# Optimization experiments

Hardware: AMD Instinct MI355X
Metric: run time of the kernel (lower is better)

Reference implementation:

```python
"""One inference step of a hybrid decoder layer stack (Hymba-style parallel head groups).

Each layer: RMSNorm -> single combined input projection whose columns are partitioned
between two parallel head groups reading the same normalised input:
  A) Griffin RG-LRU recurrent group (12 heads x 128): gelu gate branch * RG-LRU(conv4(x_a))
  B) short gated convolution group (8 channel groups x 128): B * conv3(C * v)
Each group output gets a per-head RMSNorm; the outputs are concatenated and sent through
ONE output projection, added to the residual. Then RMSNorm -> gated MLP whose gate branch
passes a causal depthwise width-3 convolution before GeLU (ConvFFN), residual add.
A final RMSNorm closes the trunk. 16 learned meta tokens are prepended to prompt sequences.

Inputs:
  x_prompt        (BATCH, SEQ, D_MODEL)
  x_sample        (DEC_BATCH, DEC_SEQ, D_MODEL)
  state_lru_h     (DEPTH, DEC_BATCH, D_A)              RG-LRU hidden state
  state_lru_conv  (DEPTH, DEC_BATCH, CONV_A-1, D_A)    last 3 pre-conv rows of RG-LRU branch
  state_sconv     (DEPTH, DEC_BATCH, CONV_B-1, D_B)    last 2 rows of C*v (short-conv input)
  state_ffn_conv  (DEPTH, DEC_BATCH, CONV_F-1, D_FF)   last 2 up-projected gate rows of ConvFFN
  meta_tokens     (N_META, D_MODEL)
  per-layer weights stacked on a leading DEPTH axis, g_final (D_MODEL,)

Output tuple:
  y_prompt            (BATCH, SEQ, D_MODEL)
  y_sample            (DEC_BATCH, DEC_SEQ, D_MODEL)
  new_p_lru_h         (DEPTH, BATCH, D_A)
  new_p_lru_conv      (DEPTH, BATCH, CONV_A-1, D_A)
  new_p_sconv         (DEPTH, BATCH, CONV_B-1, D_B)
  new_p_ffn_conv      (DEPTH, BATCH, CONV_F-1, D_FF)
  new_s_lru_h         (DEPTH, DEC_BATCH, D_A)
  new_s_lru_conv      (DEPTH, DEC_BATCH, CONV_A-1, D_A)
  new_s_sconv         (DEPTH, DEC_BATCH, CONV_B-1, D_B)
  new_s_ffn_conv      (DEPTH, DEC_BATCH, CONV_F-1, D_FF)
"""
import jax, jax.numpy as jnp
from jax import lax

D_MODEL = 2048
BATCH = 4
SEQ = 2048
DEPTH = 1
DEC_BATCH = 128
DEC_SEQ = 8

N_META = 16
D_A = 1536
LRU_BLOCK = 128
N_LRU_BLOCKS = D_A // LRU_BLOCK
CONV_A = 4
LRU_C = 8.0
D_B = 1024
N_SC_GROUPS = 8
CONV_B = 3
D_MIX = D_A + D_B
D_IN = 2 * D_A + 3 * D_B
D_FF = 3 * D_MODEL
CONV_F = 3
EPS = 1e-6


def rmsnorm(x, g):
    xf = x.astype(jnp.float32)
    ms = jnp.mean(xf * xf, axis=-1, keepdims=True)
    return (xf * lax.rsqrt(ms + EPS) * g.astype(jnp.float32)).astype(x.dtype)


def group_rmsnorm(y, g, n_groups):
    shp = y.shape
    yf = y.astype(jnp.float32).reshape(shp[:-1] + (n_groups, shp[-1] // n_groups))
    ms = jnp.mean(yf * yf, axis=-1, keepdims=True)
    yn = (yf * lax.rsqrt(ms + EPS)).reshape(shp)
    return (yn * g.astype(jnp.float32)).astype(y.dtype)


def causal_dwconv(x, buf, w):
    width = w.shape[0]
    t_len = x.shape[1]
    xp = jnp.concatenate([buf.astype(x.dtype), x], axis=1)
    w = w.astype(x.dtype)
    y = xp[:, 0:t_len] * w[0]
    for k in range(1, width):
        y = y + xp[:, k:k + t_len] * w[k]
    return y, xp[:, t_len:]


def rg_lru(x, h0, w_gate_a, b_gate_a, w_gate_x, b_gate_x, lam):
    bsz, t_len, _ = x.shape
    xf = x.astype(jnp.float32)
    xb = xf.reshape(bsz, t_len, N_LRU_BLOCKS, LRU_BLOCK)
    r = jax.nn.sigmoid(jnp.einsum("btnk,nkj->btnj", xb, w_gate_a.astype(jnp.float32)).reshape(bsz, t_len, D_A)
                       + b_gate_a.astype(jnp.float32))
    i = jax.nn.sigmoid(jnp.einsum("btnk,nkj->btnj", xb, w_gate_x.astype(jnp.float32)).reshape(bsz, t_len, D_A)
                       + b_gate_x.astype(jnp.float32))
    log_a = -LRU_C * r * jax.nn.softplus(-lam.astype(jnp.float32))
    a = jnp.exp(log_a)
    u = jnp.sqrt(-jnp.expm1(2.0 * log_a)) * (i * xf)

    def step(h, au):
        a_t, u_t = au
        h = a_t * h + u_t
        return h, h

    h_last, hs = lax.scan(step, h0.astype(jnp.float32),
                          (jnp.swapaxes(a, 0, 1), jnp.swapaxes(u, 0, 1)))
    return jnp.swapaxes(hs, 0, 1), h_last


def hybrid_layer(x, st_h, st_rconv, st_sconv, st_fconv,
                 g_mix, w_in, conv_a_w, conv_a_b, w_gate_a, b_gate_a, w_gate_x, b_gate_x,
                 lru_lambda, conv_b_w, g_out_a, g_out_b, w_o, g_ffn, w_up, conv_f_w,
                 conv_f_b, w_down):
    xn = rmsnorm(x, g_mix)
    z = jnp.einsum("btd,de->bte", xn, w_in)
    xa, ga, gb, gc, vb = jnp.split(z, [D_A, 2 * D_A, 2 * D_A + D_B, 2 * D_A + 2 * D_B], axis=-1)
    xa_c, new_rconv = causal_dwconv(xa, st_rconv, conv_a_w)
    xa_c = xa_c + conv_a_b
    hs, new_h = rg_lru(xa_c, st_h, w_gate_a, b_gate_a, w_gate_x, b_gate_x, lru_lambda)
    y_a = jax.nn.gelu(ga) * hs.astype(x.dtype)
    u = gc * vb
    uc, new_sconv = causal_dwconv(u, st_sconv, conv_b_w)
    y_b = gb * uc
    y_mix = jnp.concatenate([group_rmsnorm(y_a, g_out_a, N_LRU_BLOCKS),
                             group_rmsnorm(y_b, g_out_b, N_SC_GROUPS)], axis=-1)
    x = x + jnp.einsum("bte,ed->btd", y_mix, w_o)
    xn2 = rmsnorm(x, g_ffn)
    up = jnp.einsum("btd,df->btf", xn2, w_up)
    gate, val = jnp.split(up, [D_FF], axis=-1)
    gate_c, new_fconv = causal_dwconv(gate, st_fconv, conv_f_w)
    hid = jax.nn.gelu(gate_c + conv_f_b) * val
    x = x + jnp.einsum("btf,fd->btd", hid, w_down)
    return x, new_h, new_rconv, new_sconv, new_fconv


def setup_inputs(seed: int = 0) -> dict:
    key = jax.random.key(seed)
    ks = jax.random.split(key, 32)
    f32 = jnp.float32
    L = DEPTH

    def nrm(k, shape, scale):
        return jax.random.normal(k, shape, f32) * scale

    a0 = jax.random.uniform(ks[15], (L, D_A), f32, 0.9, 0.999)
    return {
        "x_prompt": nrm(ks[0], (BATCH, SEQ, D_MODEL), 1.0),
        "x_sample": nrm(ks[1], (DEC_BATCH, DEC_SEQ, D_MODEL), 1.0),
        "state_lru_h": nrm(ks[2], (L, DEC_BATCH, D_A), 0.5),
        "state_lru_conv": nrm(ks[3], (L, DEC_BATCH, CONV_A - 1, D_A), 1.0),
        "state_sconv": nrm(ks[4], (L, DEC_BATCH, CONV_B - 1, D_B), 1.0),
        "state_ffn_conv": nrm(ks[5], (L, DEC_BATCH, CONV_F - 1, D_FF), 1.0),
        "meta_tokens": nrm(ks[6], (N_META, D_MODEL), 1.0),
        "g_mix": 1.0 + nrm(ks[7], (L, D_MODEL), 0.02),
        "w_in": nrm(ks[8], (L, D_MODEL, D_IN), D_MODEL ** -0.5),
        "conv_a_w": nrm(ks[9], (L, CONV_A, D_A), CONV_A ** -0.5),
        "conv_a_b": nrm(ks[10], (L, D_A), 0.02),
        "w_gate_a": nrm(ks[11], (L, N_LRU_BLOCKS, LRU_BLOCK, LRU_BLOCK), LRU_BLOCK ** -0.5),
        "b_gate_a": nrm(ks[12], (L, D_A), 0.02),
        "w_gate_x": nrm(ks[13], (L, N_LRU_BLOCKS, LRU_BLOCK, LRU_BLOCK), LRU_BLOCK ** -0.5),
        "b_gate_x": nrm(ks[14], (L, D_A), 0.02),
        "lru_lambda": jnp.log(a0) - jnp.log1p(-a0),
        "conv_b_w": nrm(ks[16], (L, CONV_B, D_B), CONV_B ** -0.5),
        "g_out_a": 1.0 + nrm(ks[17], (L, D_A), 0.02),
        "g_out_b": 1.0 + nrm(ks[18], (L, D_B), 0.02),
        "w_o": nrm(ks[19], (L, D_MIX, D_MODEL), D_MIX ** -0.5),
        "g_ffn": 1.0 + nrm(ks[20], (L, D_MODEL), 0.02),
        "w_up": nrm(ks[21], (L, D_MODEL, 2 * D_FF), D_MODEL ** -0.5),
        "conv_f_w": nrm(ks[22], (L, CONV_F, D_FF), CONV_F ** -0.5),
        "conv_f_b": nrm(ks[23], (L, D_FF), 0.02),
        "w_down": nrm(ks[24], (L, D_FF, D_MODEL), D_FF ** -0.5),
        "g_final": 1.0 + nrm(ks[25], (D_MODEL,), 0.02),
    }


def reference(x_prompt, x_sample, state_lru_h, state_lru_conv, state_sconv, state_ffn_conv,
              meta_tokens, g_mix, w_in, conv_a_w, conv_a_b, w_gate_a, b_gate_a, w_gate_x,
              b_gate_x, lru_lambda, conv_b_w, g_out_a, g_out_b, w_o, g_ffn, w_up, conv_f_w,
              conv_f_b, w_down, g_final):
    dt = x_prompt.dtype
    meta = jnp.broadcast_to(meta_tokens.astype(dt)[None], (BATCH, N_META, D_MODEL))
    xp = jnp.concatenate([meta, x_prompt], axis=1)
    xs = x_sample
    zero_h = jnp.zeros((BATCH, D_A), jnp.float32)
    zero_rconv = jnp.zeros((BATCH, CONV_A - 1, D_A), dt)
    zero_sconv = jnp.zeros((BATCH, CONV_B - 1, D_B), dt)
    zero_fconv = jnp.zeros((BATCH, CONV_F - 1, D_FF), dt)

    p_h, p_rc, p_sc, p_fc = [], [], [], []
    s_h, s_rc, s_sc, s_fc = [], [], [], []
    for l in range(DEPTH):
        lw = (g_mix[l], w_in[l], conv_a_w[l], conv_a_b[l], w_gate_a[l], b_gate_a[l],
              w_gate_x[l], b_gate_x[l], lru_lambda[l], conv_b_w[l], g_out_a[l], g_out_b[l],
              w_o[l], g_ffn[l], w_up[l], conv_f_w[l], conv_f_b[l], w_down[l])
        xp, h1, rc1, sc1, fc1 = hybrid_layer(xp, zero_h, zero_rconv, zero_sconv, zero_fconv, *lw)
        xs, h2, rc2, sc2, fc2 = hybrid_layer(xs, state_lru_h[l], state_lru_conv[l],
                                             state_sconv[l], state_ffn_conv[l], *lw)
        p_h.append(h1); p_rc.append(rc1); p_sc.append(sc1); p_fc.append(fc1)
        s_h.append(h2); s_rc.append(rc2); s_sc.append(sc2); s_fc.append(fc2)

    y_prompt = rmsnorm(xp, g_final)[:, N_META:]
    y_sample = rmsnorm(xs, g_final)
    return (y_prompt, y_sample,
            jnp.stack(p_h), jnp.stack(p_rc), jnp.stack(p_sc), jnp.stack(p_fc),
            jnp.stack(s_h), jnp.stack(s_rc), jnp.stack(s_sc), jnp.stack(s_fc))
```

## Files before the change

### kernel.hip

```cpp
#include <hip/hip_runtime.h>
#include <cstdio>

#ifndef REP_MASK
#define REP_MASK 0x00
#endif
#ifndef MK_N_LAUNCHES
#define MK_N_LAUNCHES 1
#endif

#define LAS __attribute__((address_space(3)))
#define CAS __attribute__((address_space(4)))
typedef unsigned short bf16_t;
typedef short bf16x8 __attribute__((ext_vector_type(8)));
typedef float f32x4 __attribute__((ext_vector_type(4)));
typedef unsigned u32x4 __attribute__((ext_vector_type(4)));
typedef unsigned u32x2 __attribute__((ext_vector_type(2)));

constexpr int D = 2048, NMETA = 16, SEQ = 2048, TP = SEQ + NMETA, NB = 4, MPR = NB * TP;
constexpr int NS = 128, TS = 8, MSR = NS * TS, M = MPR + MSR;
constexpr int MP = 9472;
constexpr int DA = 1536, DB = 1024, DIN = 6144, DMIX = 2560, DFF = 6144, NH = 12;
constexpr float EPS = 1e-6f;
constexpr int NCH = 33;
constexpr size_t O_YP = 0, O_YS = O_YP + (size_t)NB * SEQ * D, O_PH = O_YS + (size_t)MSR * D, O_PRC = O_PH + NB * DA,
// ... 339 lines not shown
            for (int m = 0; m < 4; ++m) {
                const int r = u.pm * 256 + ai * 128 + wr * 64 + m * 16 + fr;
                const float* yd = y_row_ptr(out, r); const float* ys = (yd ? yd : out) + col0;
#pragma unroll
                for (int bj = 0; bj < 2; ++bj) { xv[m][bj][0] = *(const f32x4*)(ys + bj * 128); xv[m][bj][1] = *(const f32x4*)(ys + bj * 128 + 4); }
            }
#pragma unroll
            for (int m = 0; m < 4; ++m) {
                if (!((gmask >> (ai * 4 + m)) & 1u)) continue;
                const int r = u.pm * 256 + ai * 128 + wr * 64 + m * 16 + fr;
                float* yd = y_row_ptr(out, r);
                if (yd) {
#pragma unroll
                    for (int bj = 0; bj < 2; ++bj) {
                        const int c = col0 + bj * 128;
                        *(f32x4*)(yd + c) = acc[ai][bj][m][0] + xv[m][bj][0]; *(f32x4*)(yd + c + 4) = acc[ai][bj][m][1] + xv[m][bj][1];
                    }
                }
            }
        }
    }
};
struct EpiFFN {
    static constexpr bool SPLIT = false;
    const float *cw, *cb, *st_fc; bf16_t* hid; float* out; const LAS float* rstab;
    __device__ __forceinline__ void operator()(Acc& acc, const pg8::Unit& u, int wr, int wc, int fr, int fq) const {
        asm volatile("" : "+v"(fr), "+v"(fq));
        const int gbase = 252 * u.pm - 2 + 126 * wr;
        const int f0 = 128 * u.pn + 32 * wc + 8 * fq;
        const f32x4 w0a = *(const f32x4*)(cw + f0), w0b = *(const f32x4*)(cw + f0 + 4);
        const f32x4 w1a = *(const f32x4*)(cw + DFF + f0), w1b = *(const f32x4*)(cw + DFF + f0 + 4);
        const f32x4 w2a = *(const f32x4*)(cw + 2 * DFF + f0), w2b = *(const f32x4*)(cw + 2 * DFF + f0 + 4);
        const f32x4 bba = *(const f32x4*)(cb + f0), bbb = *(const f32x4*)(cb + f0 + 4);
        const LAS float* rt = rstab + u.idx * 256 + wr * 128 + fr;
#pragma unroll
        for (int ai = 0; ai < 2; ++ai)
#pragma unroll
            for (int m = 0; m < 4; ++m) {
                const float rs = rt[64 * ai + 16 * m];
#pragma unroll
                for (int bj = 0; bj < 2; ++bj)
#pragma unroll
                    for (int n = 0; n < 2; ++n) acc[ai][bj][m][n] *= rs;
            }
        const bool has_samples = 252 * u.pm + 252 > MPR;
#pragma unroll
        for (int ai = 0; ai < 2; ++ai)
#pragma unroll
            for (int m = 0; m < 4; ++m) {
                const int j = 64 * ai + 16 * m + fr, r = gbase + j;
                const bool valid = (j >= 2) && (r < M);
                const f32x4 c0 = acc[ai][0][m][0], c1 = acc[ai][0][m][1];
                const int pai = (m == 0) ? (ai == 0 ? 0 : ai - 1) : ai, pm_ = (m == 0) ? (ai == 0 ? 0 : 3) : m - 1;
                const f32x4 q0 = acc[pai][0][pm_][0], q1 = acc[pai][0][pm_][1];
                f32x4 p1a, p1b, p2a, p2b;
#pragma unroll
                for (int e = 0; e < 4; ++e) {
                    p1a[e] = dppf<0x111>(dppf<0x121>(0.f, q0[e]), c0[e]); p1b[e] = dppf<0x111>(dppf<0x121>(0.f, q1[e]), c1[e]);
                    p2a[e] = dppf<0x112>(dppf<0x122>(0.f, q0[e]), c0[e]); p2b[e] = dppf<0x112>(dppf<0x122>(0.f, q1[e]), c1[e]);
                }
                int is_s, seq, t; row_decode(valid ? r : 0, is_s, seq, t);
                if (!has_samples) {
                    const f32x4 zz = (f32x4){0.f, 0.f, 0.f, 0.f};
                    if (t == 0) { p1a = zz; p1b = zz; }
                    if (t < 2) { p2a = zz; p2b = zz; }
                } else if (valid && t < 2) {
                    f32x4 s0a = (f32x4){0.f, 0.f, 0.f, 0.f}, s0b = s0a, s1a = s0a, s1b = s0a;
                    if (is_s) { const float* sp = st_fc + (size_t)seq * 2 * DFF + f0; s0a = *(const f32x4*)sp; s0b = *(const f32x4*)(sp + 4); s1a = *(const f32x4*)(sp + DFF); s1b = *(const f32x4*)(sp + DFF + 4); }
                    if (t == 0) { p1a = s1a; p1b = s1b; p2a = s0a; p2b = s0b; } else { p2a = s1a; p2b = s1b; }
                }
                const f32x4 ga = w0a * p2a + w1a * p1a + w2a * c0 + bba, gb = w0b * p2b + w1b * p1b + w2b * c1 + bbb;
                const f32x4 va = acc[ai][1][m][0], vb = acc[ai][1][m][1];
                if (valid) {
                    u32x4 w;
                    w.x = cvt_pk_bf16(gelu_tanh(ga[0]) * va[0], gelu_tanh(ga[1]) * va[1]); w.y = cvt_pk_bf16(gelu_tanh(ga[2]) * va[2], gelu_tanh(ga[3]) * va[3]);
                    w.z = cvt_pk_bf16(gelu_tanh(gb[0]) * vb[0], gelu_tanh(gb[1]) * vb[1]); w.w = cvt_pk_bf16(gelu_tanh(gb[2]) * vb[2], gelu_tanh(gb[3]) * vb[3]);
                    *(u32x4*)(hid + (size_t)r * DFF + f0) = w;
                    const int T = is_s ? TS : TP;
                    if (t >= T - 2) { float* so = out + (is_s ? O_SFC : O_PFC) + ((size_t)seq * 2 + (t - (T - 2))) * DFF + f0; *(f32x4*)so = c0; *(f32x4*)(so + 4) = c1; }
                }
                if (m & 1) __builtin_amdgcn_sched_barrier(0);
            }
    }
};
__device__ __forceinline__ void ffn_rstd_table(const float* ssq, LAS float* tab, const pg8::StaticOrder& S) {
    const int tid = opaque_tid(), q = tid >> 1, half = tid & 1;
    pg8::Unit u;
    for (int i = 0; S.next(i, u); ++i) {
        int r = 252 * u.pm - 2 + 126 * (q >> 7) + (q & 127); r = r < 0 ? 0 : (r >= M ? M - 1 : r);
        const float* sp = ssq + (size_t)r * 32 + 16 * half;
        const f32x4 a = *(const f32x4*)sp, b = *(const f32x4*)(sp + 4), c = *(const f32x4*)(sp + 8), d = *(const f32x4*)(sp + 12);
        float sm = (((a[0] + a[1]) + (a[2] + a[3])) + ((b[0] + b[1]) + (b[2] + b[3]))) + (((c[0] + c[1]) + (c[2] + c[3])) + ((d[0] + d[1]) + (d[2] + d[3])));
        sm += __shfl_xor(sm, 1);
        if (half == 0) tab[i * 256 + q] = __builtin_amdgcn_rsqf(sm * (1.0f / D) + EPS);
    }
}

struct EpiProbe {
    static constexpr bool SPLIT = false;
    bf16_t* hid;
    __device__ __forceinline__ void operator()(const Acc& acc, const pg8::Unit& u, int wr, int wc, int fr, int fq) const {
        asm volatile("" : "+v"(fr), "+v"(fq));
        const int gbase = 252 * u.pm - 2 + 126 * wr, f0 = 128 * u.pn + 32 * wc + 8 * fq;
#pragma unroll
        for (int ai = 0; ai < 2; ++ai)
#pragma unroll
            for (int m = 0; m < 4; ++m) {
                const int j = 64 * ai + 16 * m + fr, r = gbase + j;
                if (j >= 2 && r < M) { const f32x4 a = acc[ai][0][m][0] + acc[ai][1][m][0], b = acc[ai][0][m][1] + acc[ai][1][m][1];
                    u32x4 w; w.x = cvt_pk_bf16(a[0], a[1]); w.y = cvt_pk_bf16(a[2], a[3]); w.z = cvt_pk_bf16(b[0], b[1]); w.w = cvt_pk_bf16(b[2], b[3]);
                    *(u32x4*)(hid + (size_t)r * DFF + f0) = w; }
            }
    }
};

__device__ __forceinline__ int invperm32(int q) { return 16 * ((q >> 2) & 1) + 4 * (q >> 3) + (q & 3); }
__device__ __forceinline__ void p0_transpose_item(const float* W, int K, int N, const float* kscale, bf16_t* WT, int mode, LAS float* scr, int item, int lane) {
    const int nblk = N / 32, kb = item / nblk, nb = item % nblk, k0 = 64 * kb, n0 = 32 * nb;
    float v[32];
    const float* src = W + (size_t)(k0 + (lane >> 5)) * N + n0 + (lane & 31);
#pragma unroll
    for (int i = 0; i < 32; ++i) v[i] = src[(size_t)(2 * i) * N];
#pragma unroll
    for (int i = 0; i < 32; ++i) scr[(2 * i + (lane >> 5)) * 33 + (lane & 31)] = v[i];
    asm volatile("s_waitcnt lgkmcnt(0)" ::: "memory");
    int rbase = n0;
    if (mode == 1) { const int bj = n0 >= DFF ? 1 : 0, f = n0 - bj * DFF; rbase = 256 * (f >> 7) + 128 * bj + (f & 96); }
    const int c = lane & 7;
    f32x4 ks0 = (f32x4){1.f, 1.f, 1.f, 1.f}, ks1 = ks0;
    if (kscale) { ks0 = *(const f32x4*)(kscale + k0 + 8 * c); ks1 = *(const f32x4*)(kscale + k0 + 8 * c + 4); }
#pragma unroll
    for (int j = 0; j < 4; ++j) { const int n = (lane >> 3) + 8 * j; const LAS float* sp = scr + (8 * c) * 33 + n;
        u32x4 o; o.x = cvt_pk_bf16(sp[0 * 33] * ks0[0], sp[1 * 33] * ks0[1]); o.y = cvt_pk_bf16(sp[2 * 33] * ks0[2], sp[3 * 33] * ks0[3]);
        o.z = cvt_pk_bf16(sp[4 * 33] * ks1[0], sp[5 * 33] * ks1[1]); o.w = cvt_pk_bf16(sp[6 * 33] * ks1[2], sp[7 * 33] * ks1[3]);
        *(u32x4*)(WT + (size_t)(rbase + (mode == 2 ? n : invperm32(n))) * K + k0 + 8 * c) = o; }
    asm volatile("s_waitcnt lgkmcnt(0)" ::: "memory");
}
constexpr int I_IN = (D / 64) * (DIN / 32), I_O = (DMIX / 64) * (D / 32), I_UP = (D / 64) * (2 * DFF / 32), I_DN = (DFF / 64) * (D / 32), I_G = 2 * NH * 8;
constexpr int IT_O = I_IN, IT_UP = IT_O + I_O, IT_DN = IT_UP + I_UP, IT_G = IT_DN + I_DN, IT_END = IT_G + I_G;
__device__ __forceinline__ void convert_items(PRef p, LAS unsigned char* lds, int rank, int nwaves, int lo, int hi) {
    const int tid_ = opaque_tid(), lane = tid_ & 63, wave = tid_ >> 6;
    unsigned char* ws = p.ws;
    LAS float* scr = (LAS float*)(lds + wave * 16384);
    for (int it = lo + rank; it < hi; it += nwaves) {
        int r = it;
        if (r < I_IN) { p0_transpose_item(p.w_in, D, DIN, p.g_mix, (bf16_t*)(ws + WS_WIN), 0, scr, r, lane); continue; } r -= I_IN;
        if (r < I_O) { p0_transpose_item(p.w_o, DMIX, D, nullptr, (bf16_t*)(ws + WS_WO), 0, scr, r, lane); continue; } r -= I_O;
        if (r < I_UP) { p0_transpose_item(p.w_up, D, 2 * DFF, p.g_ffn, (bf16_t*)(ws + WS_WUP), 1, scr, r, lane); continue; } r -= I_UP;
        if (r < I_DN) { p0_transpose_item(p.w_down, DFF, D, nullptr, (bf16_t*)(ws + WS_WDN), 0, scr, r, lane); continue; } r -= I_DN;
        { const int mat = r >> 3, sub = r & 7, gsel = mat / NH, n = mat % NH;
          p0_transpose_item((gsel ? p.w_gate_x : p.w_gate_a) + (size_t)n * 128 * 128, 128, 128, nullptr, (bf16_t*)(ws + WS_WG) + (size_t)mat * 128 * 128, 0, scr, sub, lane); }
    }
}
constexpr int P1_TAIL_WG0 = (888 % 256), P4_TAIL_WG0 = (296 % 256) * P4_SPLIT, MIX_IDLE_WG0 = 228, IT_S1 = IT_O + 9000, IT_S2 = IT_S1 + 2400, IT_S3 = IT_S2 + 2400;
__device__ __forceinline__ void phase0(PRef p, LAS unsigned char* lds, int G) {
    const int tid = opaque_tid(), lane = tid & 63, wave = tid >> 6;
    unsigned char* ws = p.ws;
    const int gw = blockIdx.x * 8 + wave, NGW = G * 8;
    convert_items(p, lds, gw, NGW, 0, IT_O);
    convert_items(p, lds, gw, NGW, IT_G, IT_END);
    { bf16_t* xb = (bf16_t*)(ws + WS_XB) + (size_t)16 * D; float* rstd1 = (float*)(ws + WS_RS1);
      for (int m = gw; m < M; m += NGW) {
          const f32x4* xr = (const f32x4*)x_row_ptr(p.x_prompt, p.x_sample, p.meta, m) + lane;
          f32x4 v[8]; float s = 0.f;
#pragma unroll
          for (int j = 0; j < 8; ++j) { v[j] = xr[64 * j]; s += (v[j][0] * v[j][0] + v[j][1] * v[j][1]) + (v[j][2] * v[j][2] + v[j][3] * v[j][3]); }
          s = wave_sum(s);
          if (lane == 0) rstd1[m] = __builtin_amdgcn_rsqf(s * (1.0f / D) + EPS);
          u32x2* o = (u32x2*)(xb + (size_t)m * D) + lane;
#pragma unroll
          for (int j = 0; j < 8; ++j) { u32x2 w; w.x = cvt_pk_bf16(v[j][0], v[j][1]); w.y = cvt_pk_bf16(v[j][2], v[j][3]); o[64 * j] = w; }
      } }
}

__device__ __forceinline__ void branch_b(PRef p, int G) {
    const bf16_t* z = (const bf16_t*)(p.ws + WS_Z); bf16_t* ym = (bf16_t*)(p.ws + WS_YM);
    const int total = (M / 4) * 128;
    for (int idx = blockIdx.x * 512 + opaque_tid(); idx < total; idx += G * 512) {
        const int m0 = (idx >> 7) * 4, g = idx & 127, ch = 8 * g;
        int is_s, seq, t0; row_decode(m0, is_s, seq, t0);
        u32x4 rc[6], rv[6], rg[4];
#pragma unroll
        for (int k = 0; k < 6; ++k) {
            const int mm = (t0 - 2 + k >= 0) ? m0 - 2 + k : m0;
            rc[k] = *(const u32x4*)(z + (size_t)mm * DIN + 4096 + ch); rv[k] = *(const u32x4*)(z + (size_t)mm * DIN + 5120 + ch);
        }
#pragma unroll
        for (int k = 0; k < 4; ++k) rg[k] = *(const u32x4*)(z + (size_t)(m0 + k) * DIN + 3072 + ch);
        const f32x4 w0a = *(const f32x4*)(p.conv_b_w + ch), w0b = *(const f32x4*)(p.conv_b_w + ch + 4), w1a = *(const f32x4*)(p.conv_b_w + DB + ch), w1b = *(const f32x4*)(p.conv_b_w + DB + ch + 4),
                    w2a = *(const f32x4*)(p.conv_b_w + 2 * DB + ch), w2b = *(const f32x4*)(p.conv_b_w + 2 * DB + ch + 4), goa = *(const f32x4*)(p.g_out_b + ch), gob = *(const f32x4*)(p.g_out_b + ch + 4);
        float u[6][8];
#pragma unroll
        for (int k = 0; k < 6; ++k) {
            float a[8], b[8]; unpack8(rc[k], a); unpack8(rv[k], b);
#pragma unroll
            for (int e = 0; e < 8; ++e) u[k][e] = a[e] * b[e];
        }
        if (t0 == 0) {
#pragma unroll
            for (int k = 0; k < 2; ++k) {
                f32x4 a = (f32x4){0.f, 0.f, 0.f, 0.f}, b = a;
                if (is_s) { const float* sp = p.st_sc + ((size_t)seq * 2 + k) * DB + ch; a = *(const f32x4*)sp; b = *(const f32x4*)(sp + 4); }
#pragma unroll
                for (int e = 0; e < 4; ++e) { u[k][e] = a[e]; u[k][4 + e] = b[e]; }
            }
        }
        const int T = is_s ? TS : TP;
#pragma unroll
        for (int k = 0; k < 4; ++k) {
            float gb[8]; unpack8(rg[k], gb);
            float y[8]; float ss = 0.f;
#pragma unroll
            for (int e = 0; e < 8; ++e) {
                const float uc = (e < 4 ? w0a[e & 3] : w0b[e & 3]) * u[k][e] + (e < 4 ? w1a[e & 3] : w1b[e & 3]) * u[k + 1][e] + (e < 4 ? w2a[e & 3] : w2b[e & 3]) * u[k + 2][e];
                y[e] = gb[e] * uc; ss += y[e] * y[e];
            }
            ss = sum16(ss);
            const float rn = __builtin_amdgcn_rsqf(ss * (1.0f / 128.0f) + EPS);
#pragma unroll
            for (int e = 0; e < 8; ++e) y[e] = y[e] * rn * (e < 4 ? goa[e & 3] : gob[e & 3]);
            *(u32x4*)(ym + (size_t)(m0 + k) * DMIX + DA + ch) = pack8(y);
            const int t = t0 + k;
            if (t >= T - 2) { float* so = p.out + (is_s ? O_SSC : O_PSC) + ((size_t)seq * 2 + (t - (T - 2))) * DB + ch;
                *(f32x4*)so = (f32x4){u[k + 2][0], u[k + 2][1], u[k + 2][2], u[k + 2][3]}; *(f32x4*)(so + 4) = (f32x4){u[k + 2][4], u[k + 2][5], u[k + 2][6], u[k + 2][7]}; }
        }
    }
}

constexpr int LW_STRIDE = 272, L_WA = 0, L_WX = 128 * LW_STRIDE, L_CT = 2 * 128 * LW_STRIDE, L_LRU_END = L_CT + 9 * 128 * 4;
static_assert(L_LRU_END <= 131072, "mixer LDS");
constexpr int LRU_WG_PER_HEAD = 19, LRU_NSEG = 33, LRU_PITEMS = NB * LRU_NSEG, LRU_SITEMS = MSR / 64;
static_assert(LRU_WG_PER_HEAD * 8 >= LRU_PITEMS + LRU_SITEMS, "waves per head");

template <int CTRL, int BANK> __device__ __forceinline__ float dppfb(float old, float src) {
    return __builtin_bit_cast(float, __builtin_amdgcn_update_dpp(__builtin_bit_cast(int, old), __builtin_bit_cast(int, src), CTRL, 0xF, BANK, false));
}
__device__ __forceinline__ float bcast15(float x, int lane) {
    return __builtin_bit_cast(float, __builtin_amdgcn_ds_bpermute(((lane & 48) | 15) << 2, __builtin_bit_cast(int, x)));
}
__device__ __forceinline__ void scan16(float& P, float& S) {
    float Sd, Pd;
    Sd = dppf<0x111>(0.f, S); Pd = dppf<0x111>(1.f, P); S = __builtin_fmaf(P, Sd, S); P *= Pd;
    Sd = dppf<0x112>(0.f, S); Pd = dppf<0x112>(1.f, P); S = __builtin_fmaf(P, Sd, S); P *= Pd;
    Sd = dppf<0x114>(0.f, S); Pd = dppf<0x114>(1.f, P); S = __builtin_fmaf(P, Sd, S); P *= Pd;
    Sd = dppf<0x118>(0.f, S); Pd = dppf<0x118>(1.f, P); S = __builtin_fmaf(P, Sd, S); P *= Pd;
}
__device__ __forceinline__ void scan8(float& P, float& S, int t) {
    float Sd, Pd;
    Sd = dppf<0x111>(0.f, S); Pd = dppf<0x111>(1.f, P); if (t < 1) { Sd = 0.f; Pd = 1.f; } S = __builtin_fmaf(P, Sd, S); P *= Pd;
    Sd = dppf<0x112>(0.f, S); Pd = dppf<0x112>(1.f, P); if (t < 2) { Sd = 0.f; Pd = 1.f; } S = __builtin_fmaf(P, Sd, S); P *= Pd;
    Sd = dppfb<0x114, 0xA>(0.f, S); Pd = dppfb<0x114, 0xA>(1.f, P); S = __builtin_fmaf(P, Sd, S); P *= Pd;
}

template <int PASS, bool IS_S>
__device__ __forceinline__ void lru_wave_item(PRef p, LAS unsigned char* lds, int n, int b, int seg) {
    const int lane = opaque_tid() & 63, fr = lane & 15, fq = lane >> 4;
    const bf16_t* z = (const bf16_t*)(p.ws + WS_Z);
    bf16_t* ym = (bf16_t*)(p.ws + WS_YM);
    float* tot = (float*)(p.ws + WS_TOT);
    const LAS float* CT = (const LAS float*)(lds + L_CT) + 8 * fq;
    const int gch = n * 128 + 8 * fq;
    const int r0 = IS_S ? MPR + b * 64 : b * TP + seg * 64;
    const int nblk = IS_S ? 4 : (seg == LRU_NSEG - 1 ? 1 : 4);
    float hin[4][8], Pt[4][8];
    u32x4 prevx[4];
#pragma unroll
    for (int ks = 0; ks < 4; ++ks) {
#pragma unroll
        for (int e = 0; e < 8; ++e) { hin[ks][e] = 0.f; Pt[ks][e] = 1.f; }
        prevx[ks] = (u32x4){0u, 0u, 0u, 0u};
    }
    if constexpr (!IS_S) {
        if (seg > 0) {
#pragma unroll
            for (int ks = 0; ks < 4; ++ks) prevx[ks] = *(const u32x4*)(z + (size_t)(r0 - 16 + fr) * DIN + gch + 32 * ks);
            if constexpr (PASS == 2) {
#pragma unroll 1
                for (int round = 0; round < 2; ++round) {
                    const int s = 16 * round + fr;
                    if (16 * round >= seg) break;
                    const bool have = s < seg;
                    const float* tp = tot + ((size_t)(b * LRU_NSEG + (have ? s : 0)) * 2) * DA + gch;
#pragma unroll
                    for (int ks = 0; ks < 4; ++ks) {
                        const f32x4 P0 = *(const f32x4*)(tp + 32 * ks), P1 = *(const f32x4*)(tp + 32 * ks + 4), S0 = *(const f32x4*)(tp + DA + 32 * ks), S1 = *(const f32x4*)(tp + DA + 32 * ks + 4);
#pragma unroll
                        for (int e = 0; e < 8; ++e) {
                            float P = have ? (e < 4 ? P0[e & 3] : P1[e & 3]) : 1.f, S = have ? (e < 4 ? S0[e & 3] : S1[e & 3]) : 0.f;
                            scan16(P, S);
                            const float Pc = bcast15(P, lane), Sc = bcast15(S, lane);
                            hin[ks][e] = __builtin_fmaf(Pc, hin[ks][e], Sc);
                        }
                    }
                }
            }
        }
    }
    u32x4 xnext[4];
#pragma unroll
    for (int ks = 0; ks < 4; ++ks) xnext[ks] = *(const u32x4*)(z + (size_t)(r0 + fr) * DIN + gch + 32 * ks);
#pragma unroll 1
    for (int blk = 0; blk < nblk; ++blk) {
        const int r = r0 + 16 * blk + fr;
        const int t8 = fr & 7, sq = (r - MPR) >> 3;
        u32x4 x4[4], g4[4];
#pragma unroll
        for (int ks = 0; ks < 4; ++ks) { x4[ks] = xnext[ks]; if constexpr (PASS == 2) g4[ks] = *(const u32x4*)(z + (size_t)r * DIN + DA + gch + 32 * ks); }
        { const int rn_ = (blk + 1 < nblk) ? r + 16 : r;
#pragma unroll
          for (int ks = 0; ks < 4; ++ks) xnext[ks] = *(const u32x4*)(z + (size_t)rn_ * DIN + gch + 32 * ks); }
        float xc[4][8];
        bf16x8 bfrag[4];
#pragma unroll
        for (int ks = 0; ks < 4; ++ks) {
            float xf[8]; unpack8(x4[ks], xf);
            const f32x4 w0a = *(const LAS f32x4*)(CT + 0 * 128 + 32 * ks), w0b = *(const LAS f32x4*)(CT + 0 * 128 + 32 * ks + 4);
            const f32x4 w1a = *(const LAS f32x4*)(CT + 1 * 128 + 32 * ks), w1b = *(const LAS f32x4*)(CT + 1 * 128 + 32 * ks + 4);
            const f32x4 w2a = *(const LAS f32x4*)(CT + 2 * 128 + 32 * ks), w2b = *(const LAS f32x4*)(CT + 2 * 128 + 32 * ks + 4);
            const f32x4 w3a = *(const LAS f32x4*)(CT + 3 * 128 + 32 * ks), w3b = *(const LAS f32x4*)(CT + 3 * 128 + 32 * ks + 4);
            const f32x4 cba = *(const LAS f32x4*)(CT + 4 * 128 + 32 * ks), cbb = *(const LAS f32x4*)(CT + 4 * 128 + 32 * ks + 4);
            if constexpr (IS_S) {
                const float* sp = p.st_rc + (size_t)sq * 3 * DA + gch + 32 * ks;
                const f32x4 b0a = *(const f32x4*)sp, b0b = *(const f32x4*)(sp + 4), b1a = *(const f32x4*)(sp + DA), b1b = *(const f32x4*)(sp + DA + 4), b2a = *(const f32x4*)(sp + 2 * DA), b2b = *(const f32x4*)(sp + 2 * DA + 4);
#pragma unroll
                for (int e = 0; e < 8; ++e) {
                    const float bb0 = e < 4 ? b0a[e & 3] : b0b[e & 3], bb1 = e < 4 ? b1a[e & 3] : b1b[e & 3], bb2 = e < 4 ? b2a[e & 3] : b2b[e & 3];
                    const float s1 = dppf<0x111>(0.f, xf[e]), s2 = dppf<0x112>(0.f, xf[e]), s3 = dppf<0x113>(0.f, xf[e]);
                    const float x1 = t8 >= 1 ? s1 : bb2;
                    const float x2 = t8 >= 2 ? s2 : (t8 == 1 ? bb2 : bb1);
                    const float x3 = t8 >= 3 ? s3 : (t8 == 2 ? bb2 : (t8 == 1 ? bb1 : bb0));
                    const float w0 = e < 4 ? w0a[e & 3] : w0b[e & 3], w1 = e < 4 ? w1a[e & 3] : w1b[e & 3], w2 = e < 4 ? w2a[e & 3] : w2b[e & 3], w3 = e < 4 ? w3a[e & 3] : w3b[e & 3];
                    xc[ks][e] = (e < 4 ? cba[e & 3] : cbb[e & 3]) + w3 * xf[e] + w2 * x1 + w1 * x2 + w0 * x3;
                }
            } else {
                float pf[8]; unpack8(prevx[ks], pf);
#pragma unroll
                for (int e = 0; e < 8; ++e) {
                    const float x1 = dppf<0x111>(dppf<0x121>(0.f, pf[e]), xf[e]);
                    const float x2 = dppf<0x112>(dppf<0x122>(0.f, pf[e]), xf[e]);
                    const float x3 = dppf<0x113>(dppf<0x123>(0.f, pf[e]), xf[e]);
                    const float w0 = e < 4 ? w0a[e & 3] : w0b[e & 3], w1 = e < 4 ? w1a[e & 3] : w1b[e & 3], w2 = e < 4 ? w2a[e & 3] : w2b[e & 3], w3 = e < 4 ? w3a[e & 3] : w3b[e & 3];
                    xc[ks][e] = (e < 4 ? cba[e & 3] : cbb[e & 3]) + w3 * xf[e] + w2 * x1 + w1 * x2 + w0 * x3;
                }
                prevx[ks] = x4[ks];
            }
            bfrag[ks] = __builtin_bit_cast(bf16x8, pack8(xc[ks]));
        }
        f32x4 aa[8], ax[8];
#pragma unroll
        for (int nb = 0; nb < 8; ++nb) { aa[nb] = (f32x4){0.f, 0.f, 0.f, 0.f}; ax[nb] = (f32x4){0.f, 0.f, 0.f, 0.f}; }
#pragma unroll
        for (int ks = 0; ks < 4; ++ks)
#pragma unroll
            for (int nb = 0; nb < 8; ++nb) {
                const bf16x8 wa = *(const LAS bf16x8*)(lds + L_WA + (16 * nb + fr) * LW_STRIDE + (32 * ks + 8 * fq) * 2);
                const bf16x8 wx = *(const LAS bf16x8*)(lds + L_WX + (16 * nb + fr) * LW_STRIDE + (32 * ks + 8 * fq) * 2);
                aa[nb] = __builtin_amdgcn_mfma_f32_16x16x32_bf16(wa, bfrag[ks], aa[nb], 0, 0, 0);
                ax[nb] = __builtin_amdgcn_mfma_f32_16x16x32_bf16(wx, bfrag[ks], ax[nb], 0, 0, 0);
            }
        float y[4][8]; float ss = 0.f;
#pragma unroll
        for (int ks = 0; ks < 4; ++ks) {
            const f32x4 bga0 = *(const LAS f32x4*)(CT + 5 * 128 + 32 * ks), bga1 = *(const LAS f32x4*)(CT + 5 * 128 + 32 * ks + 4);
            const f32x4 bgx0 = *(const LAS f32x4*)(CT + 6 * 128 + 32 * ks), bgx1 = *(const LAS f32x4*)(CT + 6 * 128 + 32 * ks + 4);
            const f32x4 sp0 = *(const LAS f32x4*)(CT + 7 * 128 + 32 * ks), sp1 = *(const LAS f32x4*)(CT + 7 * 128 + 32 * ks + 4);
            float gav[8];
            if constexpr (PASS == 2) unpack8(g4[ks], gav);
            f32x4 h0a, h0b;
            if constexpr (IS_S) { const float* hp = p.st_h + (size_t)sq * DA + gch + 32 * ks; h0a = *(const f32x4*)hp; h0b = *(const f32x4*)(hp + 4); }
            float hv[8];
#pragma unroll
            for (int e = 0; e < 8; ++e) {
                const int nb = 2 * ks + (e >> 2), rg = e & 3;
                const float rr = sigmoidf_(aa[nb][rg] + (e < 4 ? bga0[rg] : bga1[rg])), ii = sigmoidf_(ax[nb][rg] + (e < 4 ? bgx0[rg] : bgx1[rg]));
                const float la = -8.0f * rr * (e < 4 ? sp0[rg] : sp1[rg]);
                const float a = __expf(la);
                const float om = __builtin_fmaf(-a, a, 1.0f);
                float P = a, S = __builtin_amdgcn_sqrtf(om > 0.f ? om : 0.f) * (ii * xc[ks][e]);
                float h;
                if constexpr (IS_S) { scan8(P, S, t8); h = __builtin_fmaf(P, e < 4 ? h0a[rg] : h0b[rg], S); }
                else {
                    scan16(P, S);
                    h = __builtin_fmaf(P, hin[ks][e], S);
                    hin[ks][e] = bcast15(h, lane);
                    if constexpr (PASS == 1) Pt[ks][e] *= bcast15(P, lane);
                }
                hv[e] = h;
                if constexpr (PASS == 2) { y[ks][e] = gelu_tanh(gav[e]) * h; ss += y[ks][e] * y[ks][e]; }
            }
            if constexpr (PASS == 2) {
                if (IS_S ? (t8 == 7) : (seg == LRU_NSEG - 1 && fr == 15)) {
                    float* ho = p.out + (IS_S ? O_SH + (size_t)sq * DA : O_PH + (size_t)b * DA) + gch + 32 * ks;
                    *(f32x4*)ho = (f32x4){hv[0], hv[1], hv[2], hv[3]}; *(f32x4*)(ho + 4) = (f32x4){hv[4], hv[5], hv[6], hv[7]};
                }
            }
        }
        if constexpr (PASS == 2) {
            ss += __shfl_xor(ss, 16); ss += __shfl_xor(ss, 32);
            const float rn = __builtin_amdgcn_rsqf(ss * (1.0f / 128.0f) + EPS);
#pragma unroll
            for (int ks = 0; ks < 4; ++ks) {
                const f32x4 g0 = *(const LAS f32x4*)(CT + 8 * 128 + 32 * ks), g1 = *(const LAS f32x4*)(CT + 8 * 128 + 32 * ks + 4);
                float o[8];
#pragma unroll
                for (int e = 0; e < 8; ++e) o[e] = y[ks][e] * rn * (e < 4 ? g0[e & 3] : g1[e & 3]);
                *(u32x4*)(ym + (size_t)r * DMIX + gch + 32 * ks) = pack8(o);
            }
        }
    }
    if constexpr (PASS == 1 && !IS_S) {
        if (fr == 0) {
            float* tp = tot + ((size_t)(b * LRU_NSEG + seg) * 2) * DA + gch;
#pragma unroll
            for (int ks = 0; ks < 4; ++ks) {
                *(f32x4*)(tp + 32 * ks) = (f32x4){Pt[ks][0], Pt[ks][1], Pt[ks][2], Pt[ks][3]}; *(f32x4*)(tp + 32 * ks + 4) = (f32x4){Pt[ks][4], Pt[ks][5], Pt[ks][6], Pt[ks][7]};
                *(f32x4*)(tp + DA + 32 * ks) = (f32x4){hin[ks][0], hin[ks][1], hin[ks][2], hin[ks][3]}; *(f32x4*)(tp + DA + 32 * ks + 4) = (f32x4){hin[ks][4], hin[ks][5], hin[ks][6], hin[ks][7]};
            }
        }
    }
}
template <int PASS>
__device__ __forceinline__ void mixer_phase(PRef p, LAS unsigned char* lds, int G) {
    const int tid = opaque_tid(), wave = __builtin_amdgcn_readfirstlane(tid >> 6);
    for (int v = blockIdx.x; v < NH * LRU_WG_PER_HEAD; v += G) {
        const int n = v / LRU_WG_PER_HEAD;
        __syncthreads();
        {
            const bf16_t* wg = (const bf16_t*)(p.ws + WS_WG);
            for (int i = tid; i < 2 * 128 * 16; i += 512) { const int g = i >> 11, row = (i >> 4) & 127, c16 = i & 15;
                *(LAS u32x4*)(lds + g * L_WX + row * LW_STRIDE + c16 * 16) = *(const u32x4*)(wg + (((size_t)g * NH + n) * 128 + row) * 128 + c16 * 8); }
            LAS float* CTw = (LAS float*)(lds + L_CT);
            for (int i = tid; i < 9 * 128; i += 512) { const int k = i >> 7, c = i & 127, ch = n * 128 + c;
                float vv;
                if (k < 4) vv = p.conv_a_w[k * DA + ch]; else if (k == 4) vv = p.conv_a_b[ch]; else if (k == 5) vv = p.b_gate_a[ch]; else if (k == 6) vv = p.b_gate_x[ch];
                else if (k == 7) vv = log1pf(__expf(-p.lam[ch])); else vv = p.g_out_a[ch];
                CTw[i] = vv; }
        }
        __syncthreads();
        const int wi = (v % LRU_WG_PER_HEAD) * 8 + wave;
        if (wi < LRU_PITEMS) lru_wave_item<PASS, false>(p, lds, n, wi / LRU_NSEG, wi % LRU_NSEG);
        else if (PASS == 2 && wi < LRU_PITEMS + LRU_SITEMS) lru_wave_item<PASS, true>(p, lds, n, wi - LRU_PITEMS, 0);
    }
    if (G == 256 && (int)blockIdx.x >= MIX_IDLE_WG0) convert_items(p, lds, ((int)blockIdx.x - MIX_IDLE_WG0) * 8 + wave, (G - MIX_IDLE_WG0) * 8, PASS == 1 ? IT_S1 : IT_S2, PASS == 1 ? IT_S2 : IT_S3);
    if (PASS == 1) { branch_b(p, G); if ((REP_MASK >> 11) & 1) branch_b(p, G); }
}

__device__ __forceinline__ void final_phase(PRef p, int G, float* probe_dst = nullptr) {
    const int tid_ = opaque_tid(), lane = tid_ & 63, gw = blockIdx.x * 8 + (tid_ >> 6), NGW = G * 8;
    f32x4 gf[8];
#pragma unroll
    for (int j = 0; j < 8; ++j) gf[j] = ((const f32x4*)p.g_final)[lane + 64 * j];
    for (int r = gw; r < NB * SEQ + MSR; r += NGW) {
        f32x4* yr = (f32x4*)(p.out + (size_t)r * D) + lane;
        f32x4 v[8]; float s = 0.f;
#pragma unroll
        for (int j = 0; j < 8; ++j) { v[j] = yr[64 * j]; s += (v[j][0] * v[j][0] + v[j][1] * v[j][1]) + (v[j][2] * v[j][2] + v[j][3] * v[j][3]); }
        s = wave_sum(s);
        const float rs = __builtin_amdgcn_rsqf(s * (1.0f / D) + EPS);
        f32x4* yo = probe_dst ? (f32x4*)(probe_dst + (size_t)r * D) + lane : yr;
#pragma unroll
        for (int j = 0; j < 8; ++j) yo[64 * j] = v[j] * rs * gf[j];
    }
}


#define XB_TMO      128
#define XB_XCNT(j)  (256  + 64 * (j))
#define XB_XSUB(j)  (1280 + 64 * (j))
#define XB_XGEN(j)  (2304 + 64 * (j))
#define XB_TOP      3328
#define XB_TOPGEN   3392
#define XCD_BAR_WORDS 3456
#define XB_SPIN_CAP (1u << 18)
__device__ __forceinline__ unsigned xb_ld(unsigned* p)              { return __hip_atomic_load(p, __ATOMIC_RELAXED, __HIP_MEMORY_SCOPE_AGENT); }
__device__ __forceinline__ unsigned xb_add(unsigned* p, unsigned v) { return __hip_atomic_fetch_add(p, v, __ATOMIC_RELAXED, __HIP_MEMORY_SCOPE_AGENT); }
__device__ __forceinline__ unsigned xb_xcc_id() { return (unsigned)__builtin_amdgcn_s_getreg((3 << 11) | 20) & 0xFu; }
#define XB_SPIN(cond, bar) do { unsigned _sp = 0; while (cond) { __builtin_amdgcn_s_sleep(1); \
    if ((++_sp & 255u) == 0u) { if (xb_ld(&(bar)[XB_TMO])) break; if (_sp > XB_SPIN_CAP) { atomicAdd(&(bar)[XB_TMO], 1u); break; } } } } while (0)
struct XcdBarrier { unsigned* bar; unsigned x; volatile LAS unsigned* st; };
__device__ __forceinline__ XcdBarrier xcd_barrier_post(unsigned* bar, volatile LAS unsigned* st) {
    XcdBarrier b; b.bar = bar; b.x = xb_xcc_id(); b.st = st;
    if (threadIdx.x == 0) (void)xb_add(&bar[XB_XCNT(b.x)], 1u);
    return b;
}
__device__ __forceinline__ void xcd_barrier_complete(unsigned* bar, unsigned x, unsigned& nloc, unsigned& nx) {
    const unsigned G = gridDim.x * gridDim.y * gridDim.z;
    unsigned sum, cnt, mine, sp = 0u;
    for (;;) {
        sum = 0u; cnt = 0u; mine = 0u;
#pragma unroll
        for (unsigned j = 0; j < 16; ++j) { const unsigned c = xb_ld(&bar[XB_XCNT(j)]); sum += c; cnt += (c > 0u) ? 1u : 0u; mine = (j == x) ? c : mine; }
        if (sum == G) break;
        __builtin_amdgcn_s_sleep(1);
        if ((++sp & 255u) == 0u) { if (xb_ld(&bar[XB_TMO])) break; if (sp > XB_SPIN_CAP) { atomicAdd(&bar[XB_TMO], 1u); break; } }
    }
    nloc = mine > 0u ? mine : 1u; nx = cnt > 0u ? cnt : 1u;
}
__device__ __forceinline__ void xcd_barrier(const XcdBarrier& b) {
    asm volatile("s_waitcnt vmcnt(0)" ::: "memory");
    __syncthreads();
    if (threadIdx.x == 0) {
        unsigned* bar = b.bar;
        __builtin_amdgcn_s_waitcnt(0);
        unsigned nloc = b.st[0], nx = b.st[1];
        if (nloc == 0u) { xcd_barrier_complete(bar, b.x, nloc, nx); b.st[0] = nloc; b.st[1] = nx; }
        const unsigned old = xb_add(&bar[XB_XSUB(b.x)], 1u);
        const unsigned gen = old / nloc;
        if (old + 1u == (gen + 1u) * nloc) {
            __builtin_amdgcn_fence(__ATOMIC_RELEASE, "agent");
            asm volatile("s_waitcnt vmcnt(0)" ::: "memory");
            const unsigned og = xb_add(&bar[XB_TOP], 1u);
            const unsigned tg = og / nx;
            if (og + 1u == (tg + 1u) * nx) xb_add(&bar[XB_TOPGEN], 1u);
            else XB_SPIN(xb_ld(&bar[XB_TOPGEN]) == tg, bar);
            __builtin_amdgcn_fence(__ATOMIC_ACQUIRE, "agent");
            xb_add(&bar[XB_XGEN(b.x)], 1u);
            asm volatile("s_waitcnt vmcnt(0)" ::: "memory");
        } else {
            XB_SPIN(xb_ld(&bar[XB_XGEN(b.x)]) == gen, bar);
            __builtin_amdgcn_fence(__ATOMIC_ACQUIRE, "agent");
            asm volatile("s_waitcnt vmcnt(0)" ::: "memory");
        }
    }
    __syncthreads();
}

constexpr int LDS_BYTES = 131072 + 1024 + 8 * 1024;
constexpr int N_PHASES = 8;
__global__ void __launch_bounds__(512, 2) hymba_fwd(Params p) {
    extern __shared__ __attribute__((aligned(16))) unsigned char lds_raw[];
    LAS unsigned char* lds = (LAS unsigned char*)lds_raw;
    constexpr int G = GRID;
    if ((int)gridDim.x != GRID) return;
    const CAS Params* kp = (const CAS Params*)__builtin_amdgcn_kernarg_segment_ptr();
#define P_HERE (*({ const CAS Params* q_ = kp; asm volatile("" : "+s"(q_)); q_; }))
    unsigned char* ws = p.ws;
    volatile LAS unsigned* misc = (volatile LAS unsigned*)(lds + 131072);
    if (threadIdx.x < 8) misc[threadIdx.x] = 0u;
    __syncthreads();
    XcdBarrier bar = xcd_barrier_post((unsigned*)ws, misc);
    const int lo = p.ph_lo, hi = p.ph_hi;
#ifndef PH_MASK
#define PH_MASK 0xff
#endif
#define IN(k) (((PH_MASK >> (k)) & 1) && lo <= (k) && (k) < hi)
#define SEAM(k) do { if (IN(k) && IN((k) + 1)) xcd_barrier(bar); } while (0)
#define REPEAT(k) for (int rep_ = 0; rep_ < ((((REP_MASK) >> (k)) & 1) ? 2 : 1); ++rep_, (rep_ < ((((REP_MASK) >> (k)) & 1) ? 2 : 1) ? xcd_barrier(bar) : (void)0))
    if (IN(0)) REPEAT(0) phase0(P_HERE, lds, G);
    SEAM(0);
    if (IN(1)) REPEAT(1) {
        pg8::Gemm g{(const bf16_t*)(ws + WS_XB) + (size_t)16 * D, (const bf16_t*)(ws + WS_WIN), MP / 256, DIN / 256, D, (size_t)256 * D * 2, (size_t)128 * D * 2};
        pg8::StaticOrder S; S.init(g.nM, g.nN, G, (int)blockIdx.x, D / 64, 1);
        PRef q = P_HERE; EpiZ E{(const float*)(ws + WS_RS1), (bf16_t*)(ws + WS_Z), q.out};
        pg8::gemm_phase<EpiZ, false, true, true>(lds, g, S, E, nullptr, nullptr);
        if ((int)blockIdx.x >= P1_TAIL_WG0 && G == 256) convert_items(P_HERE, lds, ((int)blockIdx.x - P1_TAIL_WG0) * 8 + (opaque_tid() >> 6), (G - P1_TAIL_WG0) * 8, IT_O, IT_S1);
        else if (G != 256) convert_items(P_HERE, lds, (int)blockIdx.x * 8 + (opaque_tid() >> 6), G * 8, IT_O, IT_S3);
    }
    SEAM(1);
    if (IN(2)) REPEAT(2) mixer_phase<1>(P_HERE, lds, G);
    SEAM(2);
    if (IN(3)) REPEAT(3) mixer_phase<2>(P_HERE, lds, G);
    SEAM(3);
    if (IN(4)) REPEAT(4) {
        pg8::Gemm g{(const bf16_t*)(ws + WS_YM), (const bf16_t*)(ws + WS_WO), MP / 256, D / 256, DMIX, (size_t)256 * DMIX * 2, (size_t)128 * DMIX * 2};
        pg8::StaticOrder S; S.init(g.nM, g.nN, G, (int)blockIdx.x, DMIX / 64, P4_SPLIT);
        PRef q = P_HERE; EpiX1 E{q.x_prompt, q.x_sample, q.meta, q.out, (bf16_t*)(ws + WS_XB) + (size_t)16 * D, (float*)(ws + WS_SSQ)};
        pg8::gemm_phase<EpiX1, false, true, true>(lds, g, S, E, (float*)(ws + WS_Z), (unsigned*)ws + CW_TK4);
        if ((int)blockIdx.x >= P4_TAIL_WG0 && G == 256) convert_items(P_HERE, lds, ((int)blockIdx.x - P4_TAIL_WG0) * 8 + (opaque_tid() >> 6), (G - P4_TAIL_WG0) * 8, IT_S3, IT_G);
        else if (G != 256) convert_items(P_HERE, lds, (int)blockIdx.x * 8 + (opaque_tid() >> 6), G * 8, IT_S3, IT_G);
    }
    SEAM(4);
    if (IN(5)) REPEAT(5) {
        pg8::Gemm g{(const bf16_t*)(ws + WS_XB) + (size_t)14 * D, (const bf16_t*)(ws + WS_WUP), 37, 2 * DFF / 256, D, (size_t)252 * D * 2, (size_t)64 * D * 2};
        pg8::StaticOrder S; S.init(g.nM, g.nN, G, (int)blockIdx.x, D / 64, 1);
        LAS float* rstab = (LAS float*)(lds + 131072 + 1024);
        ffn_rstd_table((const float*)(ws + WS_SSQ), rstab, S); __syncthreads();
        PRef q = P_HERE; EpiFFN E{q.conv_f_w, q.conv_f_b, q.st_fc, (bf16_t*)(ws + WS_Z), q.out, rstab};
        if ((REP_MASK >> 10) & 1) { EpiProbe Ep{(bf16_t*)(ws + WS_Z)}; pg8::gemm_phase<EpiProbe, true, true, true>(lds, g, S, Ep, nullptr, nullptr); xcd_barrier(bar); }
        pg8::gemm_phase<EpiFFN, true, true, true>(lds, g, S, E, nullptr, nullptr);
    }
    SEAM(5);
    if (IN(6)) {
        pg8::Gemm g{(const bf16_t*)(ws + WS_Z), (const bf16_t*)(ws + WS_WDN), MP / 256, D / 256, DFF, (size_t)256 * DFF * 2, (size_t)128 * DFF * 2};
        pg8::StaticOrder S; S.init(g.nM, g.nN, G, (int)blockIdx.x, DFF / 64, P6_SPLIT);
        PRef q = P_HERE; EpiOut E{q.out};
        if ((REP_MASK >> 6) & 1) { pg8::gemm_phase<EpiOut, false, true, true>(lds, g, S, E, (float*)(ws + WS_WIN), (unsigned*)ws + CW_TK6, true); xcd_barrier(bar); }
        if ((REP_MASK >> 9) & 1) { pg8::StaticOrder S3; S3.init(g.nM, g.nN, G, (int)blockIdx.x, DFF / 64, P6_SPLIT); S3.first = 1; EpiOut E3{(float*)(ws + WS_END)};
            pg8::gemm_phase<EpiOut, false, true, true>(lds, g, S3, E3, (float*)(ws + WS_WIN), (unsigned*)ws + CW_TK6 + 64 * 64); xcd_barrier(bar); }
// ... 36 lines not shown
```

Measured before the change: 1.128 ms.

## Interleave paired DPP scans in inline asm and fold log2e constants into gate tables

Replaces the per-element scan16 with an inline-asm scan16x2 that interleaves two independent prefix scans using fused v_fmac/v_mul DPP instructions, hiding DPP latency. Precomputes the gate biases and decay constant pre-scaled by -log2(e), so sigmoid and exp become exp2/rcp intrinsics. Splits the LRU element loop into compute, scan and combine stages. It also skips reloading the per-head LDS tables in pass 2 when the same grid already ran pass 1, and rebalances the idle-workgroup conversion item ranges. The risks are stale LDS if the head mapping differs between passes, and hand-written DPP hazards.

```diff
diff --git a/kernel.hip b/kernel.hip
--- a/kernel.hip
+++ b/kernel.hip
@@ -515,7 +515,7 @@
           p0_transpose_item((gsel ? p.w_gate_x : p.w_gate_a) + (size_t)n * 128 * 128, 128, 128, nullptr, (bf16_t*)(ws + WS_WG) + (size_t)mat * 128 * 128, 0, scr, sub, lane); }
     }
 }
-constexpr int P1_TAIL_WG0 = (888 % 256), P4_TAIL_WG0 = (296 % 256) * P4_SPLIT, MIX_IDLE_WG0 = 228, IT_S1 = IT_O + 9000, IT_S2 = IT_S1 + 2400, IT_S3 = IT_S2 + 2400;
+constexpr int P1_TAIL_WG0 = (888 % 256), P4_TAIL_WG0 = (296 % 256) * P4_SPLIT, MIX_IDLE_WG0 = 228, IT_S1 = IT_O + 10600, IT_S2 = IT_S1 + 1600, IT_S3 = IT_S2 + 1600;
 __device__ __forceinline__ void phase0(PRef p, LAS unsigned char* lds, int G) {
     const int tid = opaque_tid(), lane = tid & 63, wave = tid >> 6;
     unsigned char* ws = p.ws;
@@ -607,6 +607,28 @@
     Sd = dppf<0x112>(0.f, S); Pd = dppf<0x112>(1.f, P); S = __builtin_fmaf(P, Sd, S); P *= Pd;
     Sd = dppf<0x114>(0.f, S); Pd = dppf<0x114>(1.f, P); S = __builtin_fmaf(P, Sd, S); P *= Pd;
     Sd = dppf<0x118>(0.f, S); Pd = dppf<0x118>(1.f, P); S = __builtin_fmaf(P, Sd, S); P *= Pd;
+}
+__device__ __forceinline__ void scan16x2(float& P1, float& S1, float& P2, float& S2) {
+    asm volatile(
+        "s_nop 1\n\t"
+        "v_fmac_f32_dpp %1, %1, %0 row_shr:1 row_mask:0xf bank_mask:0xf bound_ctrl:1\n\t"
+        "v_fmac_f32_dpp %3, %3, %2 row_shr:1 row_mask:0xf bank_mask:0xf bound_ctrl:1\n\t"
+        "v_mul_f32_dpp %0, %0, %0 row_shr:1 row_mask:0xf bank_mask:0xf\n\t"
+        "v_mul_f32_dpp %2, %2, %2 row_shr:1 row_mask:0xf bank_mask:0xf\n\t"
+        "v_fmac_f32_dpp %1, %1, %0 row_shr:2 row_mask:0xf bank_mask:0xf bound_ctrl:1\n\t"
+        "v_fmac_f32_dpp %3, %3, %2 row_shr:2 row_mask:0xf bank_mask:0xf bound_ctrl:1\n\t"
+        "v_mul_f32_dpp %0, %0, %0 row_shr:2 row_mask:0xf bank_mask:0xf\n\t"
+        "v_mul_f32_dpp %2, %2, %2 row_shr:2 row_mask:0xf bank_mask:0xf\n\t"
+        "v_fmac_f32_dpp %1, %1, %0 row_shr:4 row_mask:0xf bank_mask:0xf bound_ctrl:1\n\t"
+        "v_fmac_f32_dpp %3, %3, %2 row_shr:4 row_mask:0xf bank_mask:0xf bound_ctrl:1\n\t"
+        "v_mul_f32_dpp %0, %0, %0 row_shr:4 row_mask:0xf bank_mask:0xf\n\t"
+        "v_mul_f32_dpp %2, %2, %2 row_shr:4 row_mask:0xf bank_mask:0xf\n\t"
+        "v_fmac_f32_dpp %1, %1, %0 row_shr:8 row_mask:0xf bank_mask:0xf bound_ctrl:1\n\t"
+        "v_fmac_f32_dpp %3, %3, %2 row_shr:8 row_mask:0xf bank_mask:0xf bound_ctrl:1\n\t"
+        "v_mul_f32_dpp %0, %0, %0 row_shr:8 row_mask:0xf bank_mask:0xf\n\t"
+        "v_mul_f32_dpp %2, %2, %2 row_shr:8 row_mask:0xf bank_mask:0xf\n\t"
+        "s_nop 0"
+        : "+v"(P1), "+v"(S1), "+v"(P2), "+v"(S2));
 }
 __device__ __forceinline__ void scan8(float& P, float& S, int t) {
     float Sd, Pd;
@@ -648,11 +670,12 @@
                     for (int ks = 0; ks < 4; ++ks) {
                         const f32x4 P0 = *(const f32x4*)(tp + 32 * ks), P1 = *(const f32x4*)(tp + 32 * ks + 4), S0 = *(const f32x4*)(tp + DA + 32 * ks), S1 = *(const f32x4*)(tp + DA + 32 * ks + 4);
 #pragma unroll
-                        for (int e = 0; e < 8; ++e) {
-                            float P = have ? (e < 4 ? P0[e & 3] : P1[e & 3]) : 1.f, S = have ? (e < 4 ? S0[e & 3] : S1[e & 3]) : 0.f;
-                            scan16(P, S);
-                            const float Pc = bcast15(P, lane), Sc = bcast15(S, lane);
-                            hin[ks][e] = __builtin_fmaf(Pc, hin[ks][e], Sc);
+                        for (int e = 0; e < 8; e += 2) {
+                            float Pa = have ? (e < 4 ? P0[e & 3] : P1[e & 3]) : 1.f, Sa = have ? (e < 4 ? S0[e & 3] : S1[e & 3]) : 0.f;
+                            float Pb = have ? (e < 4 ? P0[(e + 1) & 3] : P1[(e + 1) & 3]) : 1.f, Sb = have ? (e < 4 ? S0[(e + 1) & 3] : S1[(e + 1) & 3]) : 0.f;
+                            scan16x2(Pa, Sa, Pb, Sb);
+                            hin[ks][e] = __builtin_fmaf(bcast15(Pa, lane), hin[ks][e], bcast15(Sa, lane));
+                            hin[ks][e + 1] = __builtin_fmaf(bcast15(Pb, lane), hin[ks][e + 1], bcast15(Sb, lane));
                         }
                     }
                 }
@@ -731,25 +754,32 @@
             if constexpr (PASS == 2) unpack8(g4[ks], gav);
             f32x4 h0a, h0b;
             if constexpr (IS_S) { const float* hp = p.st_h + (size_t)sq * DA + gch + 32 * ks; h0a = *(const f32x4*)hp; h0b = *(const f32x4*)(hp + 4); }
-            float hv[8];
+            float hv[8], Pv[8], Sv[8];
 #pragma unroll
             for (int e = 0; e < 8; ++e) {
                 const int nb = 2 * ks + (e >> 2), rg = e & 3;
-                const float rr = sigmoidf_(aa[nb][rg] + (e < 4 ? bga0[rg] : bga1[rg])), ii = sigmoidf_(ax[nb][rg] + (e < 4 ? bgx0[rg] : bgx1[rg]));
-                const float la = -8.0f * rr * (e < 4 ? sp0[rg] : sp1[rg]);
-                const float a = __expf(la);
+                const float rr = __builtin_amdgcn_rcpf(1.0f + __builtin_amdgcn_exp2f(__builtin_fmaf(aa[nb][rg], -1.4426950408889634f, e < 4 ? bga0[rg] : bga1[rg])));
+                const float ii = __builtin_amdgcn_rcpf(1.0f + __builtin_amdgcn_exp2f(__builtin_fmaf(ax[nb][rg], -1.4426950408889634f, e < 4 ? bgx0[rg] : bgx1[rg])));
+                const float a = __builtin_amdgcn_exp2f(rr * (e < 4 ? sp0[rg] : sp1[rg]));
                 const float om = __builtin_fmaf(-a, a, 1.0f);
-                float P = a, S = __builtin_amdgcn_sqrtf(om > 0.f ? om : 0.f) * (ii * xc[ks][e]);
-                float h;
-                if constexpr (IS_S) { scan8(P, S, t8); h = __builtin_fmaf(P, e < 4 ? h0a[rg] : h0b[rg], S); }
-                else {
-                    scan16(P, S);
-                    h = __builtin_fmaf(P, hin[ks][e], S);
-                    hin[ks][e] = bcast15(h, lane);
-                    if constexpr (PASS == 1) Pt[ks][e] *= bcast15(P, lane);
-                }
-                hv[e] = h;
-                if constexpr (PASS == 2) { y[ks][e] = gelu_tanh(gav[e]) * h; ss += y[ks][e] * y[ks][e]; }
+                Pv[e] = a; Sv[e] = __builtin_amdgcn_sqrtf(om > 0.f ? om : 0.f) * (ii * xc[ks][e]);
+            }
+            if constexpr (IS_S) {
+#pragma unroll
+                for (int e = 0; e < 8; ++e) { scan8(Pv[e], Sv[e], t8); hv[e] = __builtin_fmaf(Pv[e], e < 4 ? h0a[e & 3] : h0b[e & 3], Sv[e]); }
+            } else {
+#pragma unroll
+                for (int e = 0; e < 8; e += 2) scan16x2(Pv[e], Sv[e], Pv[e + 1], Sv[e + 1]);
+#pragma unroll
+                for (int e = 0; e < 8; ++e) {
+                    hv[e] = __builtin_fmaf(Pv[e], hin[ks][e], Sv[e]);
+                    hin[ks][e] = bcast15(hv[e], lane);
+                    if constexpr (PASS == 1) Pt[ks][e] *= bcast15(Pv[e], lane);
+                }
+            }
+            if constexpr (PASS == 2) {
+#pragma unroll
+                for (int e = 0; e < 8; ++e) { y[ks][e] = gelu_tanh(gav[e]) * hv[e]; ss += y[ks][e] * y[ks][e]; }
             }
             if constexpr (PASS == 2) {
                 if (IS_S ? (t8 == 7) : (seg == LRU_NSEG - 1 && fr == 15)) {
@@ -788,6 +818,7 @@
     for (int v = blockIdx.x; v < NH * LRU_WG_PER_HEAD; v += G) {
         const int n = v / LRU_WG_PER_HEAD;
         __syncthreads();
+        if (!(PASS == 2 && G == GRID && p.ph_lo <= 2))
         {
             const bf16_t* wg = (const bf16_t*)(p.ws + WS_WG);
             for (int i = tid; i < 2 * 128 * 16; i += 512) { const int g = i >> 11, row = (i >> 4) & 127, c16 = i & 15;
@@ -795,8 +826,8 @@
             LAS float* CTw = (LAS float*)(lds + L_CT);
             for (int i = tid; i < 9 * 128; i += 512) { const int k = i >> 7, c = i & 127, ch = n * 128 + c;
                 float vv;
-                if (k < 4) vv = p.conv_a_w[k * DA + ch]; else if (k == 4) vv = p.conv_a_b[ch]; else if (k == 5) vv = p.b_gate_a[ch]; else if (k == 6) vv = p.b_gate_x[ch];
-                else if (k == 7) vv = log1pf(__expf(-p.lam[ch])); else vv = p.g_out_a[ch];
+                if (k < 4) vv = p.conv_a_w[k * DA + ch]; else if (k == 4) vv = p.conv_a_b[ch]; else if (k == 5) vv = -1.4426950408889634f * p.b_gate_a[ch]; else if (k == 6) vv = -1.4426950408889634f * p.b_gate_x[ch];
+                else if (k == 7) vv = -8.0f * 1.4426950408889634f * log1pf(__expf(-p.lam[ch])); else vv = p.g_out_a[ch];
                 CTw[i] = vv; }
         }
         __syncthreads();
```

After: 1.116 ms. Within noise of the previous version (-1.0%).
